# Performance work log

Measured on AMD Instinct MI355X. Metric: run time of the kernel, lower is better.

The kernel has to match this reference:

```python
"""Hybrid autoregressive decoder trunk, two layers: interleaved + parallel token mixing with a macaron SwiGLU channel mixer.

Layer pattern: even layers use dilated sliding-window attention (ALiBi) and multi-head latent attention as parallel head groups. These share one combined input projection and one output projection, and their outputs are concatenated. Odd layers use stick-breaking attention. Every layer is [0.5*SwiGLU] -> [token mixer] -> [0.5*SwiGLU], each sub-layer pre-RMSNormed, with plain residual adds. The trunk ends with one final RMSNorm.

Input x: (BATCH, SEQ, D_MODEL) float32. Output: (BATCH, SEQ, D_MODEL).
"""
import jax, jax.numpy as jnp
from jax import lax

D_MODEL = 1024
BATCH = 16
SEQ = 2048
DEPTH = 2

N_EVEN = (DEPTH + 1) // 2
N_ODD = DEPTH // 2
D_FF = 2816
NORM_EPS = 1e-6
BLOCK = 128

A_HEADS = 8
A_HEAD_DIM = 64
A_BRANCHES = ((128, 1), (512, 4), (2048, 16))
B_HEADS = 8
B_NOPE_DIM = 64
B_ROPE_DIM = 32
B_V_DIM = 64
B_Q_RANK = 256
B_KV_RANK = 128
ROPE_THETA = 10000.0
A_QKV = 3 * A_HEADS * A_HEAD_DIM
AB_IN = A_QKV + B_Q_RANK + B_KV_RANK + B_ROPE_DIM
AB_OUT = A_HEADS * A_HEAD_DIM + B_HEADS * B_V_DIM
C_HEADS = 16
C_HEAD_DIM = 64
C_IN = 3 * C_HEADS * C_HEAD_DIM
C_OUT = C_HEADS * C_HEAD_DIM


def rmsnorm(x, g):
    xf = x.astype(jnp.float32)
    y = xf * lax.rsqrt(jnp.mean(xf * xf, axis=-1, keepdims=True) + NORM_EPS)
    return (y * g.astype(jnp.float32)).astype(x.dtype)


def swiglu(x, w_gate, w_up, w_down):
    return (jax.nn.silu(x @ w_gate) * (x @ w_up)) @ w_down


def rope(x):
    s, dr = x.shape[1], x.shape[-1]
    inv = ROPE_THETA ** (-jnp.arange(0, dr, 2, dtype=jnp.float32) / dr)
    ang = jnp.arange(s, dtype=jnp.float32)[:, None] * inv[None, :]
    cos = jnp.cos(ang)[None, :, None, :]
    sin = jnp.sin(ang)[None, :, None, :]
    xf = x.astype(jnp.float32)
    x1, x2 = xf[..., : dr // 2], xf[..., dr // 2:]
    return jnp.concatenate([x1 * cos - x2 * sin, x1 * sin + x2 * cos], axis=-1).astype(x.dtype)


def dilated_branch(q, k, v, window, dilation, slopes):
    '''One (window, dilation) branch. Query t attends to keys t, t-d, ..., t-(window/d)*d (>= 0).
    Keys are gathered by stride: the sequence is split into d residue-class subsequences, and each query attends
    within its subsequence over a causal band of window/d + 1 entries (current + previous 128-block).
    q, k, v: (b, s, h, dh). Returns normalised output (b, s, h, dh) f32, row max m and row sum l (b, s, h) f32.'''
    b, s, h, dh = q.shape
    n_back = window // dilation
    L = s // dilation
    nb = -(-L // BLOCK)
    Lp = nb * BLOCK

    def to_sub(t):
        t = t.reshape(b, L, dilation, h, dh)
        t = jnp.pad(t, ((0, 0), (0, Lp - L), (0, 0), (0, 0), (0, 0)))
        return t.reshape(b, nb, BLOCK, dilation, h, dh)

    def band(t):
        prev = jnp.pad(t, ((0, 0), (1, 0), (0, 0), (0, 0), (0, 0), (0, 0)))[:, :-1]
        return jnp.concatenate([prev, t], axis=2)

    qs = to_sub(q)
    kb = band(to_sub(k))
    vb = band(to_sub(v)).astype(jnp.float32)
    sc = jnp.einsum('bnqrhd,bnkrhd->bnrhqk', qs, kb, preferred_element_type=jnp.float32) * dh ** -0.5
    qi = jnp.arange(BLOCK)[:, None]
    kk = jnp.arange(2 * BLOCK)[None, :]
    rel = qi + BLOCK - kk
    j_abs = jnp.arange(nb)[:, None, None] * BLOCK - BLOCK + kk[None]
    valid = (rel >= 0)[None] & (rel <= n_back)[None] & (j_abs >= 0)
    bias = -slopes[:, None, None] * (rel * dilation).astype(jnp.float32)[None]
    sc = jnp.where(valid[None, :, None, None], sc + bias[None, None, None], -jnp.inf)
    m = jnp.max(sc, axis=-1)
    p = jnp.exp(sc - m[..., None])
    l = jnp.sum(p, axis=-1)
    o = jnp.einsum('bnrhqk,bnkrhd->bnqrhd', p, vb)
    m = jnp.moveaxis(m, -1, 2)
    l = jnp.moveaxis(l, -1, 2)
    o = o / l[..., None]
    o = o.reshape(b, Lp, dilation, h, dh)[:, :L].reshape(b, s, h, dh)
    m = m.reshape(b, Lp, dilation, h)[:, :L].reshape(b, s, h)
    l = l.reshape(b, Lp, dilation, h)[:, :L].reshape(b, s, h)
    return o, m, l


def dilated_attention(q, k, v):
    '''LongNet mixture of dilations. The branch outputs are combined with weights proportional to their softmax denominators.'''
    slopes = 2.0 ** (-8.0 * jnp.arange(1, A_HEADS + 1, dtype=jnp.float32) / A_HEADS)
    outs = [dilated_branch(q, k, v, w, d, slopes) for (w, d) in A_BRANCHES]
    o_all = jnp.stack([o for o, _, _ in outs])
    m_all = jnp.stack([m for _, m, _ in outs])
    l_all = jnp.stack([l for _, _, l in outs])
    den = l_all * jnp.exp(m_all - jnp.max(m_all, axis=0, keepdims=True))
    alpha = den / jnp.sum(den, axis=0, keepdims=True)
    return jnp.sum(alpha[..., None] * o_all, axis=0)


def to_blocks(t):
    b, s = t.shape[0], t.shape[1]
    return jnp.moveaxis(t.reshape((b, s // BLOCK, BLOCK) + t.shape[2:]), 1, 0)


def from_blocks(t):
    t = jnp.moveaxis(t, 0, 1)
    return t.reshape((t.shape[0], t.shape[1] * t.shape[2]) + t.shape[3:])


def mla_attention(qn, qr, kn, kr, v):
    '''Causal softmax attention of MLA. The score is q_nope.k_nope + q_rope.k_rope, with k_rope shared by all heads.
    qn, kn: (b, s, h, 64); qr: (b, s, h, 32); kr: (b, s, 32); v: (b, s, h, 64).'''
    s = qn.shape[1]
    scale = (B_NOPE_DIM + B_ROPE_DIM) ** -0.5
    kpos = jnp.arange(s)
    vf = v.astype(jnp.float32)

    def one(args):
        qn_b, qr_b, idx = args
        sc = (jnp.einsum('bqhd,bkhd->bhqk', qn_b, kn, preferred_element_type=jnp.float32)
              + jnp.einsum('bqhd,bkd->bhqk', qr_b, kr, preferred_element_type=jnp.float32)) * scale
        qpos = idx * BLOCK + jnp.arange(BLOCK)
        sc = jnp.where(kpos[None, :] <= qpos[:, None], sc, -jnp.inf)
        p = jax.nn.softmax(sc, axis=-1)
        return jnp.einsum('bhqk,bkhd->bqhd', p, vf)

    out = lax.map(one, (to_blocks(qn), to_blocks(qr), jnp.arange(s // BLOCK)))
    return from_blocks(out)


def stick_breaking_attention(q, k, v):
    '''Strictly causal stick-breaking attention with beta = sigmoid(q.k/sqrt(d)).
    A[t,s] = beta[t,s] * prod_{s<j<t} (1 - beta[t,j]), computed in log space with a reverse cumulative sum.
    q, k, v: (b, s, h, dh).'''
    s, dh = q.shape[1], q.shape[-1]
    kpos = jnp.arange(s)
    vf = v.astype(jnp.float32)

    def one(args):
        q_b, idx = args
        z = jnp.einsum('bqhd,bkhd->bhqk', q_b, k, preferred_element_type=jnp.float32) * dh ** -0.5
        qpos = idx * BLOCK + jnp.arange(BLOCK)
        strict = kpos[None, :] < qpos[:, None]
        log1m = jnp.where(strict, -jax.nn.softplus(z), 0.0)
        later = lax.cumsum(log1m, axis=3, reverse=True) - log1m
        a = jnp.where(strict, jnp.exp(jax.nn.log_sigmoid(z) + later), 0.0)
        return jnp.einsum('bhqk,bkhd->bqhd', a, vf)

    out = lax.map(one, (to_blocks(q), jnp.arange(s // BLOCK)))
    return from_blocks(out)


def mixer_ab(h, w_in, q_norm_g, w_uq, kv_norm_g, w_ukv, w_out):
    '''Even-layer mixer. One combined input projection is split into A heads and B heads; their outputs are concatenated and passed through one output projection.'''
    b, s, _ = h.shape
    proj = h @ w_in
    a_qkv = proj[..., :A_QKV].reshape(b, s, 3, A_HEADS, A_HEAD_DIM)
    c_q = proj[..., A_QKV:A_QKV + B_Q_RANK]
    c_kv = proj[..., A_QKV + B_Q_RANK:A_QKV + B_Q_RANK + B_KV_RANK]
    k_rope = proj[..., A_QKV + B_Q_RANK + B_KV_RANK:]
    o_a = dilated_attention(a_qkv[:, :, 0], a_qkv[:, :, 1], a_qkv[:, :, 2])
    q = (rmsnorm(c_q, q_norm_g) @ w_uq).reshape(b, s, B_HEADS, B_NOPE_DIM + B_ROPE_DIM)
    kv = (rmsnorm(c_kv, kv_norm_g) @ w_ukv).reshape(b, s, B_HEADS, B_NOPE_DIM + B_V_DIM)
    qn, qr = q[..., :B_NOPE_DIM], rope(q[..., B_NOPE_DIM:])
    kn, vb = kv[..., :B_NOPE_DIM], kv[..., B_NOPE_DIM:]
    kr = rope(k_rope[:, :, None, :])[:, :, 0]
    o_b = mla_attention(qn, qr, kn, kr, vb)
    o = jnp.concatenate([o_a.reshape(b, s, A_HEADS * A_HEAD_DIM),
                         o_b.reshape(b, s, B_HEADS * B_V_DIM)], axis=-1).astype(h.dtype)
    return o @ w_out


def mixer_c(h, w_in, w_out):
    b, s, _ = h.shape
    qkv = (h @ w_in).reshape(b, s, 3, C_HEADS, C_HEAD_DIM)
    o = stick_breaking_attention(qkv[:, :, 0], qkv[:, :, 1], qkv[:, :, 2])
    return o.reshape(b, s, C_OUT).astype(h.dtype) @ w_out


def setup_inputs(seed: int = 0) -> dict:
    key = jax.random.key(seed)
    ks = jax.random.split(key, 16)
    f32 = jnp.float32

    def nrm(k, shape, fan_in):
        return jax.random.normal(k, shape, f32) * fan_in ** -0.5

    def gain(k, shape):
        return 1.0 + 0.02 * jax.random.normal(k, shape, f32)

    return {
        'x': jax.random.normal(ks[0], (BATCH, SEQ, D_MODEL), f32),
        'ffn_norm_g': gain(ks[1], (DEPTH, 2, D_MODEL)),
        'mix_norm_g': gain(ks[2], (DEPTH, D_MODEL)),
        'ffn_w_gate': nrm(ks[3], (DEPTH, 2, D_MODEL, D_FF), D_MODEL),
        'ffn_w_up': nrm(ks[4], (DEPTH, 2, D_MODEL, D_FF), D_MODEL),
        'ffn_w_down': nrm(ks[5], (DEPTH, 2, D_FF, D_MODEL), D_FF),
        'ab_w_in': nrm(ks[6], (N_EVEN, D_MODEL, AB_IN), D_MODEL),
        'mla_q_norm_g': gain(ks[7], (N_EVEN, B_Q_RANK)),
        'mla_w_uq': nrm(ks[8], (N_EVEN, B_Q_RANK, B_HEADS * (B_NOPE_DIM + B_ROPE_DIM)), B_Q_RANK),
        'mla_kv_norm_g': gain(ks[9], (N_EVEN, B_KV_RANK)),
        'mla_w_ukv': nrm(ks[10], (N_EVEN, B_KV_RANK, B_HEADS * (B_NOPE_DIM + B_V_DIM)), B_KV_RANK),
        'ab_w_out': nrm(ks[11], (N_EVEN, AB_OUT, D_MODEL), AB_OUT),
        'sb_w_in': nrm(ks[12], (N_ODD, D_MODEL, C_IN), D_MODEL),
        'sb_w_out': nrm(ks[13], (N_ODD, C_OUT, D_MODEL), C_OUT),
        'final_norm_g': gain(ks[14], (D_MODEL,)),
    }


def reference(x, ffn_norm_g, mix_norm_g, ffn_w_gate, ffn_w_up, ffn_w_down, ab_w_in, mla_q_norm_g,
              mla_w_uq, mla_kv_norm_g, mla_w_ukv, ab_w_out, sb_w_in, sb_w_out, final_norm_g):
    for i in range(DEPTH):
        x = x + 0.5 * swiglu(rmsnorm(x, ffn_norm_g[i, 0]), ffn_w_gate[i, 0], ffn_w_up[i, 0], ffn_w_down[i, 0])
        h = rmsnorm(x, mix_norm_g[i])
        if i % 2 == 0:
            e = i // 2
            x = x + mixer_ab(h, ab_w_in[e], mla_q_norm_g[e], mla_w_uq[e], mla_kv_norm_g[e], mla_w_ukv[e], ab_w_out[e])
        else:
            o = i // 2
            x = x + mixer_c(h, sb_w_in[o], sb_w_out[o])
        x = x + 0.5 * swiglu(rmsnorm(x, ffn_norm_g[i, 1]), ffn_w_gate[i, 1], ffn_w_up[i, 1], ffn_w_down[i, 1])
    return rmsnorm(x, final_norm_g)
```

## Files before the change

kernel.hip:

```cpp
#include <hip/hip_runtime.h>
#include <hip/hip_cooperative_groups.h>
#include <cstdio>
#include <cstdint>
namespace cg = cooperative_groups;

__device__ __forceinline__ int opaque_tid() { int t = threadIdx.x; asm volatile("" : "+v"(t)); return t; }
namespace pg8 {
#define PG8_LAS __attribute__((address_space(3)))
typedef unsigned short bf16_t;
typedef short bf16x8 __attribute__((ext_vector_type(8)));
typedef float f32x4 __attribute__((ext_vector_type(4)));
typedef unsigned u32x4 __attribute__((ext_vector_type(4)));
constexpr int BM = 256, BK = 64, HALF = 128, HTB = HALF * BK * 2  , STAGE_BYTES = 8 * HTB, NXCD = 8, WGM = 8;

__host__ __device__ __forceinline__ int lds_byte(int r, int c) { const int st = (r >> 4) * 2 + (c >> 5), rr = r & 15, cc = c & 31, ob = rr * 64 + cc * 2; return st * 1024 + (ob ^ (((ob >> 9) & 1) << 5)); }
__host__ __device__ __forceinline__ void stage_rc(int b, int& R, int& C) { const int st = b / 1024, sb = b % 1024, swz = sb ^ (((sb >> 9) & 1) << 5); R = (st >> 1) * 16 + swz / 64; C = (st & 1) * 32 + (swz % 64) / 2; }
__host__ __device__ __forceinline__ int perm32(int rho) { const int n = rho >> 4, i = rho & 15; return 8 * (i >> 2) + 4 * n + (i & 3); }

struct Unit { int pm, pn; };
struct Gemm { const bf16_t* A; const bf16_t* Bt; int M, N, K; };

struct StaticOrder {
    int nM, nN, nwg, G, c;
    __host__ __device__ void init(int M, int N, int G_, int c_) { nM = M / BM; nN = N / BM; nwg = nM * nN; G = G_; c = c_; }
// ... 509 lines not shown
        pv_tile<64>(o, (lds_cptr)(buf + L::KB), pf, lane);
        }
        if (MODE == 1) {
            float w = lrun;
#pragma unroll
            for (int sh = 1; sh < 32; sh <<= 1) w = fmaxf(w, __shfl_xor(w, sh));
            w = (w > 0.f) ? 0.f : 1000.f;
            wminR = __builtin_bit_cast(float, __builtin_amdgcn_readfirstlane(__builtin_bit_cast(int, w)));
            if (lane == 0) ((float*)(shm + L::TOTAL))[(it & 1) * 8 + wid] = wminR;
        }
    };
    for (int it = 0; it < nt && !done; it += 2) {
        ATT_STEP(it, kr0A, kr1A, vrA)
        if (done) break;
        ATT_STEP(it + 1, kr0B, kr1B, vrB)
    }
#undef ATT_STEP
#undef ATT_TILE
#undef ATT_FETCH
    float scl = 1.0f;
    if (MODE == 0) { const float lt = lrun + __shfl_xor(lrun, 32); scl = 1.0f / lt; }
    store_o(o, scl, O + (size_t)qpos * ldo, hi);
}

__device__ __forceinline__ void sb_unit_big(const bf16_t* Q, const bf16_t* K, const bf16_t* V, int ld, bf16_t* O, int ldo, int qb, char* shm, int maxch) {
    constexpr int KS = 144, KSUB = 64 * KS, KB = 4 * KSUB, VSUB = 8192, BUF = KB + 4 * VSUB, TOTAL = 2 * BUF;
    const int tid = opaque_tid(), lane = tid & 63, r32 = lane & 31, hi = lane >> 5; const int wid = __builtin_amdgcn_readfirstlane(tid >> 6);
    const float sc = 0.125f * kLog2e;
    const int qpos = qb * 256 + wid * 32 + r32;
    bf16x8 qf[4];
#pragma unroll
    for (int s = 0; s < 4; ++s) qf[s] = *(const bf16x8*)(Q + (size_t)qpos * ld + s * 16 + hi * 8);
    const int lkey = tid >> 3, lch = tid & 7;
    const int koff = lkey * KS + lch * 16, voff = KB + (lch >> 2) * 4096 + lkey * 64 + (lch & 3) * 16;
    f32x16 o[2]; o[0] = f32x16{}; o[1] = f32x16{};
    float carry = 1.f; bool wsat = false;
    u32x4 kr[4], vr[4];
#define SBB_FETCH(c) do { const size_t cb_ = (size_t)(c) * 256 + lkey; \
        _Pragma("unroll") for (int i = 0; i < 4; ++i) { kr[i] = *(const u32x4*)(K + (cb_ + 64 * i) * ld + lch * 8); vr[i] = *(const u32x4*)(V + (cb_ + 64 * i) * ld + lch * 8); } } while (0)
    auto sub_compute = [&](int kbase, const char* kt, const char* vt) __attribute__((always_inline)) {
        f32x16 p0 = f32x16{}, p1 = f32x16{};
        const char* kp = kt + r32 * KS + hi * 16;
#pragma unroll
        for (int s = 0; s < 4; ++s) {
            const bf16x8 a0 = *(const bf16x8*)(kp + s * 32), a1 = *(const bf16x8*)(kp + 32 * KS + s * 32);
            p0 = __builtin_amdgcn_mfma_f32_32x32x16_bf16(a0, qf[s], p0, 0, 0, 0);
            p1 = __builtin_amdgcn_mfma_f32_32x32x16_bf16(a1, qf[s], p1, 0, 0, 0);
        }
        f32x16 om0, om1;
#pragma unroll
        for (int r = 0; r < 16; ++r) {
            const float e0 = __builtin_amdgcn_exp2f(-fmaxf(p0[r] * sc, -100.f)), e1 = __builtin_amdgcn_exp2f(-fmaxf(p1[r] * sc, -100.f));
            const float s0 = __builtin_amdgcn_rcpf(1.0f + e0), s1 = __builtin_amdgcn_rcpf(1.0f + e1);
            om0[r] = e0 * s0; om1[r] = e1 * s1; p0[r] = s0; p1[r] = s1;
        }
        if (kbase + 63 >= qb * 256 + wid * 32) {
#pragma unroll
            for (int r = 0; r < 16; ++r) { const int key = kbase + crow(r, hi);
                if (key >= qpos) { om0[r] = 1.f; p0[r] = 0.f; } if (key + 32 >= qpos) { om1[r] = 1.f; p1[r] = 0.f; } }
        }
        float gs[8], og[8];
#pragma unroll
        for (int g = 0; g < 4; ++g) { gs[g] = (om0[4 * g] * om0[4 * g + 1]) * (om0[4 * g + 2] * om0[4 * g + 3]); gs[4 + g] = (om1[4 * g] * om1[4 * g + 1]) * (om1[4 * g + 2] * om1[4 * g + 3]); }
#pragma unroll
        for (int g = 0; g < 8; ++g) og[g] = __shfl_xor(gs[g], 32);
        float suf = carry;
#pragma unroll
        for (int g = 7; g >= 0; --g) {
            const float T = suf * (hi == 0 ? og[g] : 1.f);
            f32x16& om = (g < 4) ? om0 : om1; f32x16& pp = (g < 4) ? p0 : p1; const int b = 4 * (g & 3);
            const float l3 = T, l2 = l3 * om[b + 3], l1 = l2 * om[b + 2], l0 = l1 * om[b + 1];
            pp[b + 3] *= l3; pp[b + 2] *= l2; pp[b + 1] *= l1; pp[b] *= l0;
            suf *= gs[g] * og[g];
        }
        carry = suf;
        bf16x8 pf[4]; pf[0] = packp(p0, 0); pf[1] = packp(p0, 8); pf[2] = packp(p1, 0); pf[3] = packp(p1, 8);
        pv_tile<64>(o, (lds_cptr)vt, pf, lane);
        wsat = !__any(carry > 0.f);
    };
    const int nch = (qb + 1 < maxch) ? qb + 1 : maxch;
    SBB_FETCH(qb);
    for (int it = 0; it < nch; ++it) {
        char* buf = shm + (it & 1) * BUF;
#pragma unroll
        for (int i = 0; i < 4; ++i) { *(u32x4*)(buf + i * KSUB + koff) = kr[i]; *(u32x4*)(buf + i * VSUB + voff) = vr[i]; }
        __syncthreads();
        if (it > 0) {
            const float* fl = (const float*)(shm + TOTAL) + ((it - 1) & 1) * 8;
            const float mnr = fminf(fminf(fminf(fl[0], fl[1]), fminf(fl[2], fl[3])), fminf(fminf(fl[4], fl[5]), fminf(fl[6], fl[7])));
            if (mnr > 0.5f) break;
        }
        if (it + 1 < nch) SBB_FETCH(qb - it - 1);
        const int cbase = (qb - it) * 256;
#pragma unroll 1
        for (int sub = 3; sub >= 0; --sub) {
            const int kbase = cbase + 64 * sub;
            if (!(kbase > qb * 256 + wid * 32 + 31) && !wsat) sub_compute(kbase, buf + sub * KSUB, buf + KB + sub * VSUB);
        }
        if (lane == 0) ((float*)(shm + TOTAL))[(it & 1) * 8 + wid] = wsat ? 1.f : 0.f;
    }
#undef SBB_FETCH
    store_o(o, 1.0f, O + (size_t)qpos * ldo, hi);
    __syncthreads();
}

__device__ __forceinline__ void sb_wave_unit(const bf16_t* Q, const bf16_t* K, const bf16_t* V, int ld, bf16_t* O, int ldo, int q0, char* wl, int lane) {
    const int r32 = lane & 31, hi = lane >> 5;
    const float sc = 0.125f * kLog2e;
    const int qpos = q0 + r32;
    bf16x8 qf[4];
#pragma unroll
    for (int s = 0; s < 4; ++s) qf[s] = *(const bf16x8*)(Q + (size_t)qpos * ld + s * 16 + hi * 8);
    f32x16 o[2]; o[0] = f32x16{}; o[1] = f32x16{};
    float carry = 1.f;
#define SBW_LOAD(j, KF, VR) do { const size_t kb_ = (size_t)(j) * 32; \
        _Pragma("unroll") for (int s = 0; s < 4; ++s) KF[s] = *(const bf16x8*)(K + (kb_ + r32) * ld + s * 16 + hi * 8); \
        _Pragma("unroll") for (int c4 = 0; c4 < 4; ++c4) VR[c4] = *(const u32x4*)(V + (kb_ + (lane >> 3) + 8 * c4) * ld + (lane & 7) * 8); } while (0)
#define SBW_TILE(j, KF, VR) do { const int kbase = (j) * 32; \
        asm volatile("s_waitcnt lgkmcnt(0)" ::: "memory"); \
        _Pragma("unroll") for (int c4 = 0; c4 < 4; ++c4) { const int key = (lane >> 3) + 8 * c4, ch = lane & 7; \
            *(u32x4*)(wl + (ch >> 2) * 2048 + key * 64 + (ch & 3) * 16) = VR[c4]; } \
        f32x16 p = f32x16{}; \
        _Pragma("unroll") for (int s = 0; s < 4; ++s) p = __builtin_amdgcn_mfma_f32_32x32x16_bf16(KF[s], qf[s], p, 0, 0, 0); \
        f32x16 om; \
        _Pragma("unroll") for (int r = 0; r < 16; ++r) { \
            const float e = __builtin_amdgcn_exp2f(-fmaxf(p[r] * sc, -100.f)); const float sg = __builtin_amdgcn_rcpf(1.0f + e); \
            om[r] = e * sg; p[r] = sg; } \
        if (kbase + 31 >= q0) { \
            _Pragma("unroll") for (int r = 0; r < 16; ++r) { if (kbase + crow(r, hi) >= qpos) { om[r] = 1.f; p[r] = 0.f; } } } \
        float gs[4], og[4]; \
        _Pragma("unroll") for (int g = 0; g < 4; ++g) gs[g] = (om[4 * g] * om[4 * g + 1]) * (om[4 * g + 2] * om[4 * g + 3]); \
        _Pragma("unroll") for (int g = 0; g < 4; ++g) og[g] = __shfl_xor(gs[g], 32); \
        float suf = carry; \
        _Pragma("unroll") for (int g = 3; g >= 0; --g) { \
            const float T = suf * (hi == 0 ? og[g] : 1.f); const int b = 4 * g; \
            const float l3 = T, l2 = l3 * om[b + 3], l1 = l2 * om[b + 2], l0 = l1 * om[b + 1]; \
            p[b + 3] *= l3; p[b + 2] *= l2; p[b + 1] *= l1; p[b] *= l0; \
            suf *= gs[g] * og[g]; } \
        carry = suf; \
        bf16x8 pf[2]; pf[0] = packp(p, 0); pf[1] = packp(p, 8); \
        asm volatile("s_waitcnt lgkmcnt(0)" ::: "memory"); \
        pv_tile<32>(o, (lds_cptr)wl, pf, lane); } while (0)
    bf16x8 kfA[4], kfB[4], kfC[4]; u32x4 vrA[4], vrB[4], vrC[4];
    int j = (q0 + 30) >> 5;
#define SBW_CL(x) ((x) < 0 ? 0 : (x))
    SBW_LOAD(j, kfA, vrA);
    SBW_LOAD(SBW_CL(j - 1), kfB, vrB);
    for (;;) {
        SBW_LOAD(SBW_CL(j - 2), kfC, vrC);
        SBW_TILE(j, kfA, vrA);
        if (j < 1 || !__any(carry > 0.f)) break;
        SBW_LOAD(SBW_CL(j - 3), kfA, vrA);
        SBW_TILE(j - 1, kfB, vrB);
        if (j < 2 || !__any(carry > 0.f)) break;
        SBW_LOAD(SBW_CL(j - 4), kfB, vrB);
        SBW_TILE(j - 2, kfC, vrC);
        if (j < 3 || !__any(carry > 0.f)) break;
        j -= 3;
    }
#undef SBW_CL
#undef SBW_LOAD
#undef SBW_TILE
    asm volatile("s_waitcnt lgkmcnt(0)" ::: "memory");
    store_o(o, 1.0f, O + (size_t)qpos * ldo, hi);
}

__device__ __forceinline__ void dil_unit(const bf16_t* QKV, float* scr, bf16_t* O, int b, int h, int blk, char* shm) {
    const int tid = opaque_tid(), lane = tid & 63, r32 = lane & 31, hi = lane >> 5; const int wid = __builtin_amdgcn_readfirstlane(tid >> 6);
    const int T0 = blk * 512; const size_t rb = (size_t)b * 2048;
    const bf16_t* Qh = QKV + h * 64; const bf16_t* Kh = QKV + 512 + h * 64; const bf16_t* Vh = QKV + 1024 + h * 64;
    const float sc = 0.125f * kLog2e, slope2 = __builtin_amdgcn_exp2f(-(float)(h + 1)) * kLog2e;
    char* wl = shm + wid * 4096;
    float* sO = scr; float* sM = scr + 512 * 64; float* sL = sM + 512;
#pragma unroll 1
    for (int br = 0; br < 3; ++br) {
        const int lg = 2 * br, d = 1 << lg;
        const float sl = slope2 * (float)d;
#pragma unroll 1
        for (int rep = 0; rep < 2; ++rep) {
            const int k = wid + 8 * rep, res = k & (d - 1), c = k >> lg, tq0 = T0 + res + d * 32 * c;
            const int tq = tq0 + d * r32;
            bf16x8 qf[4];
#pragma unroll
            for (int s = 0; s < 4; ++s) qf[s] = *(const bf16x8*)(Qh + (rb + tq) * 1536 + s * 16 + hi * 8);
            f32x16 o[2]; o[0] = f32x16{}; o[1] = f32x16{};
            float mrun = -1e30f, lrun = 0.f;
#define DIL_LOAD(kt, KF, VR) do { int ktv_ = (kt); asm volatile("" : "+s"(ktv_)); const int ik0_ = -128 + 32 * ktv_; \
                int tk_ = tq0 + d * (ik0_ + r32); tk_ = tk_ < 0 ? 0 : tk_; \
                _Pragma("unroll") for (int s = 0; s < 4; ++s) KF[s] = *(const bf16x8*)(Kh + (rb + tk_) * 1536 + s * 16 + hi * 8); \
                _Pragma("unroll") for (int c4 = 0; c4 < 4; ++c4) { const int key_ = (lane >> 3) + 8 * c4; int tv_ = tq0 + d * (ik0_ + key_); tv_ = tv_ < 0 ? 0 : tv_; \
                    VR[c4] = *(const u32x4*)(Vh + (rb + tv_) * 1536 + (lane & 7) * 8); } } while (0)
#define DIL_TILE(kt, KF, VR) do { int ktw_ = (kt); asm volatile("" : "+s"(ktw_)); const int ik0 = -128 + 32 * ktw_; \
                asm volatile("s_waitcnt lgkmcnt(0)" ::: "memory"); \
                _Pragma("unroll") for (int c4 = 0; c4 < 4; ++c4) { const int key = (lane >> 3) + 8 * c4, ch = lane & 7; \
                    *(u32x4*)(wl + (ch >> 2) * 2048 + key * 64 + (ch & 3) * 16) = VR[c4]; } \
                f32x16 p = f32x16{}; \
                _Pragma("unroll") for (int s = 0; s < 4; ++s) p = __builtin_amdgcn_mfma_f32_32x32x16_bf16(KF[s], qf[s], p, 0, 0, 0); \
                _Pragma("unroll") for (int r = 0; r < 16; ++r) { \
                    const int key = crow(r, hi), rel = r32 - (ik0 + key); \
                    const bool valid = (rel >= 0) && (rel <= 128) && (tq0 + d * (ik0 + key) >= 0); \
                    const float s2 = p[r] * sc - sl * (float)rel; \
                    p[r] = valid ? s2 : -INFINITY; } \
                float rm = max16(p); rm = fmaxf(rm, __shfl_xor(rm, 32)); \
                const float mn = fmaxf(mrun, rm), f = __builtin_amdgcn_exp2f(mrun - mn); mrun = mn; \
                _Pragma("unroll") for (int r = 0; r < 16; ++r) p[r] = __builtin_amdgcn_exp2f(p[r] - mn); \
                lrun = lrun * f + sum16(p); \
                _Pragma("unroll") for (int r = 0; r < 16; ++r) { o[0][r] *= f; o[1][r] *= f; } \
                bf16x8 pf[2]; pf[0] = packp(p, 0); pf[1] = packp(p, 8); \
                asm volatile("s_waitcnt lgkmcnt(0)" ::: "memory"); \
                pv_tile<32>(o, (lds_cptr)wl, pf, lane); } while (0)
#define DIL_LIVE(kt) (tq0 + d * (-128 + 32 * (kt) + 31) >= 0)
            bf16x8 kfA[4], kfB[4], kfC[4]; u32x4 vrA[4], vrB[4], vrC[4];
            DIL_LOAD(4, kfA, vrA);
            DIL_LOAD(3, kfB, vrB);
            DIL_LOAD(2, kfC, vrC);
            DIL_TILE(4, kfA, vrA);
            if (DIL_LIVE(3)) {
                DIL_LOAD(1, kfA, vrA);
                DIL_TILE(3, kfB, vrB);
                if (DIL_LIVE(2)) {
                    DIL_LOAD(0, kfB, vrB);
                    DIL_TILE(2, kfC, vrC);
                    if (DIL_LIVE(1)) {
                        DIL_TILE(1, kfA, vrA);
                        if (DIL_LIVE(0)) DIL_TILE(0, kfB, vrB);
                    }
                }
            }
#undef DIL_LIVE
#undef DIL_LOAD
#undef DIL_TILE
            float lt = lrun + __shfl_xor(lrun, 32);
            const int ti = tq - T0;
            float* so = sO + (size_t)ti * 64;
            if (br > 0) {
                const float ms = sM[ti], ls = sL[ti];
                const float mn = fmaxf(ms, mrun), fs = __builtin_amdgcn_exp2f(ms - mn), fb = __builtin_amdgcn_exp2f(mrun - mn);
                lt = lt * fb + ls * fs; mrun = mn;
#pragma unroll
                for (int d0 = 0; d0 < 2; ++d0)
#pragma unroll
                    for (int g = 0; g < 4; ++g) { const f32x4 st = *(const f32x4*)(so + d0 * 32 + g * 8 + hi * 4);
#pragma unroll
                        for (int j = 0; j < 4; ++j) o[d0][4 * g + j] = o[d0][4 * g + j] * fb + st[j] * fs; }
            }
            if (br < 2) {
#pragma unroll
                for (int d0 = 0; d0 < 2; ++d0)
#pragma unroll
                    for (int g = 0; g < 4; ++g) *(f32x4*)(so + d0 * 32 + g * 8 + hi * 4) = (f32x4){o[d0][4 * g], o[d0][4 * g + 1], o[d0][4 * g + 2], o[d0][4 * g + 3]};
                if (hi == 0) { sM[ti] = mrun; sL[ti] = lt; }
            } else {
                store_o(o, 1.0f / lt, O + (rb + tq) * 1024 + h * 64, hi);
            }
        }
        __threadfence_block();
        __syncthreads();
    }
}
#undef ATT_LAS
}

typedef unsigned short bf16_t;
typedef float f32x4 __attribute__((ext_vector_type(4)));
typedef unsigned u32x4 __attribute__((ext_vector_type(4)));
typedef unsigned u32x2 __attribute__((ext_vector_type(2)));
constexpr int M_TOK = 32768, DM = 1024, DFF = 2816, SEQ = 2048;
constexpr int NTHR = 512;
constexpr size_t MiB = 1u << 20;
constexpr size_t WS_ROPE = 0;
constexpr size_t WS_SS   = 1 * MiB;
constexpr size_t WS_SSQ  = 3 * MiB;
constexpr size_t WS_SSKV = 4 * MiB;
constexpr size_t WS_BAR  = 5 * MiB;
constexpr size_t WS_W    = 8 * MiB;
constexpr size_t SZ_WGU = (size_t)5632 * 1024 * 2, SZ_WD = (size_t)1024 * 2816 * 2;
constexpr size_t WS_WGU0 = WS_W;
constexpr size_t WS_WIN0 = WS_W + 4 * (SZ_WGU + SZ_WD);
constexpr size_t WS_WUQ  = WS_WIN0 + (size_t)2048 * 1024 * 2;
constexpr size_t WS_WUKV = WS_WUQ + (size_t)768 * 256 * 2;
constexpr size_t WS_WOUT0 = WS_WUKV + (size_t)1024 * 128 * 2;
constexpr size_t WS_WIN1 = WS_WOUT0 + (size_t)1024 * 1024 * 2;
constexpr size_t WS_WOUT1 = WS_WIN1 + (size_t)3072 * 1024 * 2;
constexpr size_t WS_WEND = WS_WOUT1 + (size_t)1024 * 1024 * 2;
constexpr size_t WS_XB   = 96 * MiB;
constexpr size_t WS_DIL  = 472 * MiB;
constexpr size_t WS_BIG  = 160 * MiB;
constexpr size_t WS_H    = WS_BIG;
constexpr size_t WS_AQKV = WS_BIG;
constexpr size_t WS_CQ   = WS_AQKV + 96 * MiB;
constexpr size_t WS_CKV  = WS_CQ + 16 * MiB;
constexpr size_t WS_QM   = WS_CKV + 8 * MiB;
constexpr size_t WS_KM   = WS_QM + 48 * MiB;
constexpr size_t WS_VM   = WS_KM + 48 * MiB;
constexpr size_t WS_O0   = WS_VM + 32 * MiB;
constexpr size_t WS_END0 = WS_O0 + 64 * MiB;
constexpr size_t WS_QKV1 = WS_BIG;
constexpr size_t WS_O1   = WS_QKV1 + 192 * MiB;
constexpr size_t WS_END1 = WS_O1 + 64 * MiB;
constexpr size_t WS_NEED = 512 * MiB;
static_assert(WS_WEND <= WS_XB && WS_END0 <= WS_NEED && WS_END1 <= WS_NEED && WS_H + (size_t)M_TOK * DFF * 2 <= WS_NEED, "d_ws map");
constexpr size_t DIL_SCR_BYTES = (512 * 64 + 1024) * 4;
static_assert(WS_DIL >= WS_END0 && WS_DIL + 256 * DIL_SCR_BYTES <= WS_NEED, "dilated state after the layer-0 mixer buffers");
constexpr int LDS_BYTES = 131072 + 18432;

struct Args {
    const float* x; const float* ffn_norm_g; const float* mix_norm_g; const float* w_gate; const float* w_up; const float* w_down;
    const float* ab_w_in; const float* q_norm_g; const float* w_uq; const float* kv_norm_g; const float* w_ukv; const float* ab_w_out;
    const float* sb_w_in; const float* sb_w_out; const float* final_g; float* out; unsigned char* ws; int ph_lo, ph_hi;
};

__device__ __forceinline__ unsigned f2bf(float f) { unsigned u = __builtin_bit_cast(unsigned, f); return (u + 0x7fffu + ((u >> 16) & 1u)) >> 16; }
__device__ __forceinline__ unsigned pk2(float lo, float hi) { return f2bf(lo) | (f2bf(hi) << 16); }
__device__ __forceinline__ float wave_sum(float v) {
#pragma unroll
    for (int o = 1; o < 64; o <<= 1) v += __shfl_xor(v, o);
    return v;
}
template <int MAP> __device__ __forceinline__ int wrow(int n) {
    if (MAP == 0) return n;
    return (n >> 7) * 256 + (n & 127) + (MAP == 2 ? 128 : 0);
}
__device__ __forceinline__ unsigned pkh2(float lo, float hi) { typedef _Float16 h2_ __attribute__((ext_vector_type(2))); if (!RES_FP16) return pk2(lo, hi); h2_ v = {(_Float16)lo, (_Float16)hi}; return __builtin_bit_cast(unsigned, v); }
template <int MAP, bool F16> __device__ __forceinline__ void tr_item(const float* W, int K, int N, bf16_t* WT, const float* gain, float* scr, int item, int lane) {
    const int nblk = N / 32, kb = item / nblk, nb = item % nblk, k0 = 64 * kb, n0 = 32 * nb;
    float wv[32];
    const float gl = gain ? gain[k0 + lane] : 1.0f;
#pragma unroll
    for (int i = 0; i < 32; ++i) { const int kk = 2 * i + (lane >> 5); wv[i] = W[(size_t)(k0 + kk) * N + n0 + (lane & 31)]; }
#pragma unroll
    for (int i = 0; i < 32; ++i) { const int kk = 2 * i + (lane >> 5);
        const float g0 = __builtin_bit_cast(float, __builtin_amdgcn_readlane(__builtin_bit_cast(int, gl), 2 * i)), g1 = __builtin_bit_cast(float, __builtin_amdgcn_readlane(__builtin_bit_cast(int, gl), 2 * i + 1));
        scr[kk * 33 + (lane & 31)] = wv[i] * ((lane >> 5) ? g1 : g0); }
    asm volatile("s_waitcnt lgkmcnt(0)" ::: "memory");
    const int c = lane & 7;
#pragma unroll
    for (int j = 0; j < 4; ++j) { const int n = (lane >> 3) + 8 * j; const float* s = scr + (8 * c) * 33 + n;
        u32x4 o; if (F16) { o.x = pkh2(s[0 * 33], s[1 * 33]); o.y = pkh2(s[2 * 33], s[3 * 33]); o.z = pkh2(s[4 * 33], s[5 * 33]); o.w = pkh2(s[6 * 33], s[7 * 33]); }
        else { o.x = pk2(s[0 * 33], s[1 * 33]); o.y = pk2(s[2 * 33], s[3 * 33]); o.z = pk2(s[4 * 33], s[5 * 33]); o.w = pk2(s[6 * 33], s[7 * 33]); }
        *(u32x4*)(WT + (size_t)wrow<MAP>(n0 + n) * K + k0 + 8 * c) = o; }
    asm volatile("s_waitcnt lgkmcnt(0)" ::: "memory");
}

struct TrP { const float* W; const float* gain; bf16_t* WT; int K, N, map, item; };
__device__ __forceinline__ void tr_load(const TrP& p, int lane, float (&wv)[32], float& gl) {
    const int nblk = p.N / 32, kb = p.item / nblk, nb = p.item % nblk, k0 = 64 * kb, n0 = 32 * nb;
    gl = p.gain ? p.gain[k0 + lane] : 1.0f;
#pragma unroll
    for (int i = 0; i < 32; ++i) { const int kk = 2 * i + (lane >> 5); wv[i] = p.W[(size_t)(k0 + kk) * p.N + n0 + (lane & 31)]; }
}
__device__ __forceinline__ void tr_store(const TrP& p, int lane, const float (&wv)[32], float gl, float* scr) {
    const int nblk = p.N / 32, kb = p.item / nblk, nb = p.item % nblk, k0 = 64 * kb, n0 = 32 * nb;
#pragma unroll
    for (int i = 0; i < 32; ++i) { const int kk = 2 * i + (lane >> 5);
        const float g0 = __builtin_bit_cast(float, __builtin_amdgcn_readlane(__builtin_bit_cast(int, gl), 2 * i)), g1 = __builtin_bit_cast(float, __builtin_amdgcn_readlane(__builtin_bit_cast(int, gl), 2 * i + 1));
        scr[kk * 33 + (lane & 31)] = wv[i] * ((lane >> 5) ? g1 : g0); }
    asm volatile("s_waitcnt lgkmcnt(0)" ::: "memory");
    const int c = lane & 7;
#pragma unroll
    for (int j = 0; j < 4; ++j) { const int n = (lane >> 3) + 8 * j; const float* s = scr + (8 * c) * 33 + n;
        u32x4 o; o.x = pkh2(s[0 * 33], s[1 * 33]); o.y = pkh2(s[2 * 33], s[3 * 33]); o.z = pkh2(s[4 * 33], s[5 * 33]); o.w = pkh2(s[6 * 33], s[7 * 33]);
        const int nn = n0 + n; const int rowd = (p.map == 0) ? nn : (nn >> 7) * 256 + (nn & 127) + (p.map == 2 ? 128 : 0);
        *(u32x4*)(p.WT + (size_t)rowd * p.K + k0 + 8 * c) = o; }
    asm volatile("s_waitcnt lgkmcnt(0)" ::: "memory");
}

__device__ __forceinline__ void grid_bar(unsigned* bar, unsigned nblk, unsigned& gen) {
    asm volatile("s_waitcnt vmcnt(0)" ::: "memory");
    __syncthreads();
    gen += 1u;
    if (threadIdx.x == 0) {
        __builtin_amdgcn_fence(__ATOMIC_RELEASE, "agent");
        asm volatile("s_waitcnt vmcnt(0)" ::: "memory");
        const unsigned target = gen * nblk;
        const unsigned old = __hip_atomic_fetch_add(bar, 1u, __ATOMIC_RELAXED, __HIP_MEMORY_SCOPE_AGENT);
        unsigned* flag = bar + 64;
        if (old + 1u == target) __hip_atomic_store(flag, gen, __ATOMIC_RELAXED, __HIP_MEMORY_SCOPE_AGENT);
        else { unsigned spins = 0; while (__hip_atomic_load(flag, __ATOMIC_RELAXED, __HIP_MEMORY_SCOPE_AGENT) < gen) { __builtin_amdgcn_s_sleep(2); if (++spins > (1u << 24)) break; } }
        __builtin_amdgcn_fence(__ATOMIC_ACQUIRE, "agent");
        asm volatile("s_waitcnt vmcnt(0)" ::: "memory");
    }
    __syncthreads();
}

__global__ void __launch_bounds__(NTHR, 2) mk_fwd(Args a) {
    extern __shared__ __attribute__((aligned(16))) unsigned char lds[];
    cg::grid_group grid = cg::this_grid();
    const int G = gridDim.x, bid = blockIdx.x;
    unsigned char* ws = a.ws;
    float* rope = (float*)(ws + WS_ROPE); float* ss = (float*)(ws + WS_SS); float* ssq = (float*)(ws + WS_SSQ); float* sskv = (float*)(ws + WS_SSKV);
    bf16_t* XB = (bf16_t*)(ws + WS_XB); bf16_t* H = (bf16_t*)(ws + WS_H);
    PG8_LAS unsigned char* glds = (PG8_LAS unsigned char*)lds;
    int ph = 0;
    unsigned* gbar = (unsigned*)(ws + WS_BAR); unsigned gen = 0u;
#ifndef PROBE_REPEAT
#define PROBE_REPEAT -1
#endif
#define PHASE_BEGIN if (ph >= a.ph_lo && ph < a.ph_hi) { for (int rep_ = (ph == PROBE_REPEAT ? 2 : 1); rep_ > 0; --rep_) {
#define PHASE_END(dosync_) } if ((dosync_) && ph + 1 < a.ph_hi) { if (a.ph_lo > 1000000) grid.sync(); grid_bar(gbar, (unsigned)G, gen); } } ++ph;

    PHASE_BEGIN
    {
        const int tid = opaque_tid(), lane = tid & 63, wave = __builtin_amdgcn_readfirstlane(tid >> 6);
        float* scr = (float*)(lds + wave * 16384);
        const int gw = bid * 8 + wave, NGW = G * 8;
        constexpr int I_GU = 16 * 88, I_D = 44 * 32, I_IN0 = 16 * 61, I_UQ = 4 * 24, I_UKV = 2 * 32, I_O = 16 * 32, I_IN1 = 16 * 96;
        constexpr int NITEMS = 4 * (2 * I_GU + I_D) + I_IN0 + I_UQ + I_UKV + I_O + I_IN1 + I_O;
        auto get_item = [&](int it) __attribute__((always_inline)) -> TrP {
            TrP p; int r = it;
            if (r < 4 * (2 * I_GU + I_D)) {
                const int f = r / (2 * I_GU + I_D); r -= f * (2 * I_GU + I_D);
                bf16_t* wgu = (bf16_t*)(ws + WS_WGU0 + f * (SZ_WGU + SZ_WD)); bf16_t* wd = (bf16_t*)(ws + WS_WGU0 + f * (SZ_WGU + SZ_WD) + SZ_WGU);
                const float* g = a.ffn_norm_g + f * 1024;
                if (r < I_GU) p = TrP{a.w_gate + (size_t)f * 1024 * 2816, g, wgu, 1024, 2816, 1, r};
                else if (r < 2 * I_GU) p = TrP{a.w_up + (size_t)f * 1024 * 2816, g, wgu, 1024, 2816, 2, r - I_GU};
                else p = TrP{a.w_down + (size_t)f * 2816 * 1024, nullptr, wd, 2816, 1024, 0, r - 2 * I_GU};
                return p;
            }
            r -= 4 * (2 * I_GU + I_D);
            if (r < I_IN0) return TrP{a.ab_w_in, a.mix_norm_g, (bf16_t*)(ws + WS_WIN0), 1024, 1952, 0, r}; r -= I_IN0;
            if (r < I_UQ) return TrP{a.w_uq, a.q_norm_g, (bf16_t*)(ws + WS_WUQ), 256, 768, 0, r}; r -= I_UQ;
            if (r < I_UKV) return TrP{a.w_ukv, a.kv_norm_g, (bf16_t*)(ws + WS_WUKV), 128, 1024, 0, r}; r -= I_UKV;
            if (r < I_O) return TrP{a.ab_w_out, nullptr, (bf16_t*)(ws + WS_WOUT0), 1024, 1024, 0, r}; r -= I_O;
            if (r < I_IN1) return TrP{a.sb_w_in, a.mix_norm_g + 1024, (bf16_t*)(ws + WS_WIN1), 1024, 3072, 0, r}; r -= I_IN1;
            return TrP{a.sb_w_out, nullptr, (bf16_t*)(ws + WS_WOUT1), 1024, 1024, 0, r};
        };
        if (gw < NITEMS) {
            TrP cur = get_item(gw); float wv[32], gl; tr_load(cur, lane, wv, gl);
            for (int it = gw; it < NITEMS; it += NGW) {
                const int itn = (it + NGW < NITEMS) ? it + NGW : it;
                const TrP nxt = get_item(itn); float wn[32], gn; tr_load(nxt, lane, wn, gn);
                tr_store(cur, lane, wv, gl, scr);
                cur = nxt; gl = gn;
#pragma unroll
                for (int i = 0; i < 32; ++i) wv[i] = wn[i];
            }
        }
        { u32x4* z = (u32x4*)(ws + WS_WIN0 + (size_t)1952 * 1024 * 2); const int nz = 96 * 1024 * 2 / 16;
          for (int i = bid * NTHR + tid; i < nz; i += G * NTHR) z[i] = u32x4{0u, 0u, 0u, 0u}; }
        for (int i = bid * NTHR + tid; i < 2048 * 16; i += G * NTHR) {
            const int pos = i >> 4, fi = i & 15; double inv = 1.0;
            for (int q = 0; q < fi; ++q) inv *= 0.5623413251903491;
            const double rev = (double)pos * inv * 0.15915494309189535; const double fr = rev - (double)(long long)rev;
            const float ang = (float)(fr * 6.283185307179586);
            float sv, cv; sincosf(ang, &sv, &cv);
            rope[pos * 32 + fi] = cv; rope[pos * 32 + 16 + fi] = sv;
        }
        for (int m0 = gw; m0 < M_TOK; m0 += 4 * NGW) {
            f32x4 v[4][4];
#pragma unroll
            for (int q = 0; q < 4; ++q)
#pragma unroll
                for (int j = 0; j < 4; ++j) v[q][j] = ((const f32x4*)(a.x + (size_t)(m0 + q * NGW) * 1024) + lane)[64 * j];
#pragma unroll
            for (int q = 0; q < 4; ++q) { const int m = m0 + q * NGW; float s = 0.f;
                unsigned long long* o8 = (unsigned long long*)(XB + (size_t)m * 1024) + lane;
#pragma unroll
                for (int j = 0; j < 4; ++j) { const f32x4 w = v[q][j]; s += (w[0] * w[0] + w[1] * w[1]) + (w[2] * w[2] + w[3] * w[3]);
                    o8[64 * j] = (unsigned long long)pkh2(w[0], w[1]) | ((unsigned long long)pkh2(w[2], w[3]) << 32); }
                s = wave_sum(s);
                if (lane < 16) ss[(size_t)m * 16 + lane] = (lane == 0) ? s : 0.f; }
        }
        __syncthreads();
    }
    PHASE_END(true)

#define GEMM_PHASE(EPI, E, Aptr, Bptr, Nn, Kk) do { int kk_ = (Kk), nn_ = (Nn); asm volatile("" : "+s"(kk_), "+s"(nn_)); pg8::Gemm g_{(const bf16_t*)(Aptr), (const bf16_t*)(Bptr), M_TOK, nn_, kk_}; pg8::StaticOrder S_; S_.init(M_TOK, nn_, G, bid); \
        pg8::gemm_phase<EPI, pg8::StaticOrder, true, true>(glds, g_, S_, E); } while (0)

#pragma unroll 1
    for (int layer = 0; layer < 2; ++layer) {
#pragma unroll 1
        for (int half = 0; half < 2; ++half) {
            const int f = layer * 2 + half;
            const bf16_t* wgu = (const bf16_t*)(ws + WS_WGU0 + f * (SZ_WGU + SZ_WD)); const bf16_t* wd = (const bf16_t*)(ws + WS_WGU0 + f * (SZ_WGU + SZ_WD) + SZ_WGU);
            PHASE_BEGIN
            { pg8::EpiGU E{ss, H}; GEMM_PHASE(pg8::EpiGU, E, XB, wgu, 5632, 1024); }
            PHASE_END(true)
            PHASE_BEGIN
                        { if (f == 0) { pg8::EpiResidT<true> E{a.x, XB, ss, (rep_ == 2) ? 0.f : 0.5f, (float*)(lds + 131072)}; GEMM_PHASE(pg8::EpiResidT<true>, E, H, wd, 1024, 2816); }
              else { pg8::EpiResidT<false> E{a.x, XB, ss, (rep_ == 2) ? 0.f : 0.5f, (float*)(lds + 131072)}; GEMM_PHASE(pg8::EpiResidT<false>, E, H, wd, 1024, 2816); } }
            PHASE_END(true)
            if (half == 1) continue;
            if (layer == 0) {
                bf16_t* AQKV = (bf16_t*)(ws + WS_AQKV); bf16_t* CQ = (bf16_t*)(ws + WS_CQ); bf16_t* CKV = (bf16_t*)(ws + WS_CKV);
                bf16_t* QM = (bf16_t*)(ws + WS_QM); bf16_t* KM = (bf16_t*)(ws + WS_KM); bf16_t* VM = (bf16_t*)(ws + WS_VM); bf16_t* O0 = (bf16_t*)(ws + WS_O0);
                PHASE_BEGIN
                { pg8::EpiInAB E{ss, AQKV, CQ, CKV, KM, ssq, sskv, rope}; GEMM_PHASE(pg8::EpiInAB, E, XB, ws + WS_WIN0, 2048, 1024); }
                PHASE_END(true)
                PHASE_BEGIN
                { pg8::EpiUQ E{ssq, QM, rope}; GEMM_PHASE(pg8::EpiUQ, E, CQ, ws + WS_WUQ, 768, 256); }
                { pg8::EpiUKV E{sskv, KM, VM}; GEMM_PHASE(pg8::EpiUKV, E, CKV, ws + WS_WUKV, 1024, 128); }
                __syncthreads();
                for (int u = bid; u < 512; u += G) {
                    const int blk = u & 3, h = (u >> 2) & 7, b = u >> 5;
                    att::dil_unit(AQKV, (float*)(ws + WS_DIL + (size_t)bid * DIL_SCR_BYTES), O0, b, h, blk, (char*)lds);
                }
                PHASE_END(true)
                PHASE_BEGIN
                for (int i = 0; i < 4; ++i) {
                    const int v = bid + i * G; if (v >= 1024) break;
                    const int c = v & 255, rnd = v >> 8, bh = c >> 1, s = c & 1;
                    const int qb = (rnd == 0) ? s : (rnd == 1) ? 7 - s : (rnd == 2) ? 2 + s : 5 - s;
                    const int b = bh >> 3, h = bh & 7; const size_t rb = (size_t)b * 2048;
                    att::attn_unit<96, 0>(QM + rb * 768 + h * 96, 768, KM + rb * 768 + h * 96, 768, VM + rb * 512 + h * 64, 512, O0 + rb * 1024 + 512 + h * 64, 1024, qb, (char*)lds,
                                          0.10206207261596575f * att::kLog2e);
                }
                __syncthreads();
                PHASE_END(true)
                PHASE_BEGIN
                { pg8::EpiResidT<false> E{a.x, XB, ss, (rep_ == 2) ? 0.f : 1.0f, (float*)(lds + 131072)}; GEMM_PHASE(pg8::EpiResidT<false>, E, O0, ws + WS_WOUT0, 1024, 1024); }
                PHASE_END(true)
            } else {
                bf16_t* QKV = (bf16_t*)(ws + WS_QKV1); bf16_t* O1 = (bf16_t*)(ws + WS_O1);
                PHASE_BEGIN
                { pg8::EpiScale E{ss, QKV, 3072}; GEMM_PHASE(pg8::EpiScale, E, XB, ws + WS_WIN1, 3072, 1024); }
                PHASE_END(true)
                PHASE_BEGIN
                {
                    const int tid = opaque_tid(), lane = tid & 63, wave = __builtin_amdgcn_readfirstlane(tid >> 6);
                    for (int bh = bid; bh < 256; bh += G) {
                        const int b = bh >> 4, h = bh & 15; const size_t rb = (size_t)b * 2048;
                        for (int rnd = 7; rnd >= 0; --rnd)
                            att::sb_wave_unit(QKV + rb * 3072 + h * 64, QKV + rb * 3072 + 1024 + h * 64, QKV + rb * 3072 + 2048 + h * 64, 3072, O1 + rb * 1024 + h * 64, 1024, (rnd * 8 + wave) * 32, (char*)lds + wave * 4096, lane);
                    }
                }
                __syncthreads();
                PHASE_END(true)
                PHASE_BEGIN
                { pg8::EpiResidT<false> E{a.x, XB, ss, (rep_ == 2) ? 0.f : 1.0f, (float*)(lds + 131072)}; GEMM_PHASE(pg8::EpiResidT<false>, E, O1, ws + WS_WOUT1, 1024, 1024); }
                PHASE_END(true)
            }
        }
    }
    PHASE_BEGIN
    {
        const int tid = opaque_tid(), lane = tid & 63, wave = __builtin_amdgcn_readfirstlane(tid >> 6);
        const int gw = bid * 8 + wave, NGW = G * 8;
        f32x4 gv[4];
#pragma unroll
        for (int j = 0; j < 4; ++j) gv[j] = ((const f32x4*)a.final_g + lane)[64 * j];
        for (int m0 = gw; m0 < M_TOK; m0 += 4 * NGW) {
            u32x2 v[4][4]; float sq[4];
#pragma unroll
            for (int q = 0; q < 4; ++q) { const int m = m0 + q * NGW; sq[q] = (lane < 16) ? ss[(size_t)m * 16 + lane] : 0.f;
#pragma unroll
                for (int j = 0; j < 4; ++j) v[q][j] = ((const u32x2*)(XB + (size_t)m * 1024) + lane)[64 * j]; }
#pragma unroll
            for (int q = 0; q < 4; ++q) { const int m = m0 + q * NGW; const float rs = __builtin_amdgcn_rsqf(wave_sum(sq[q]) * (1.0f / 1024.0f) + 1e-6f);
                f32x4* xr = (f32x4*)(a.out + (size_t)m * 1024) + lane;
#pragma unroll
                for (int j = 0; j < 4; ++j) xr[64 * j] = pg8::unpk4h(v[q][j]) * rs * gv[j]; }
        }
    }
    PHASE_END(false)
#undef PHASE_BEGIN
#undef PHASE_END
#undef GEMM_PHASE
}

extern "C" void kernel_launch(void* const* d_in, const int* in_sizes, int n_in, void* d_out, int out_size, void* d_ws, size_t ws_size, hipStream_t stream) {
    static int grid = 0;
    if (grid == 0) {
        if (n_in != 15 || in_sizes[0] != M_TOK * DM || out_size != M_TOK * DM || ws_size < WS_NEED) {
            fprintf(stderr, "kernel_launch: unexpected shapes (n_in %d in0 %d out %d ws %zu)\n", n_in, n_in > 0 ? in_sizes[0] : -1, out_size, ws_size); grid = -1; return; }
        int dev = 0, cus = 0, per_cu = 0;
        (void)hipGetDevice(&dev); (void)hipDeviceGetAttribute(&cus, hipDeviceAttributeMultiprocessorCount, dev);
        if (hipFuncSetAttribute((const void*)mk_fwd, hipFuncAttributeMaxDynamicSharedMemorySize, LDS_BYTES) != hipSuccess) { fprintf(stderr, "kernel_launch: hipFuncSetAttribute failed\n"); grid = -1; return; }
        if (hipOccupancyMaxActiveBlocksPerMultiprocessor(&per_cu, (const void*)mk_fwd, NTHR, LDS_BYTES) != hipSuccess || per_cu < 1) { fprintf(stderr, "kernel_launch: occupancy query failed (%d)\n", per_cu); per_cu = 1; }
        (void)hipGetLastError();
        grid = cus * 1;
        if (grid <= 0) grid = 256;
    }
    if (grid < 0) return;
    Args a{};
    a.x = (const float*)d_in[0]; a.ffn_norm_g = (const float*)d_in[1]; a.mix_norm_g = (const float*)d_in[2]; a.w_gate = (const float*)d_in[3]; a.w_up = (const float*)d_in[4]; a.w_down = (const float*)d_in[5];
    a.ab_w_in = (const float*)d_in[6]; a.q_norm_g = (const float*)d_in[7]; a.w_uq = (const float*)d_in[8]; a.kv_norm_g = (const float*)d_in[9]; a.w_ukv = (const float*)d_in[10]; a.ab_w_out = (const float*)d_in[11];
    a.sb_w_in = (const float*)d_in[12]; a.sb_w_out = (const float*)d_in[13]; a.final_g = (const float*)d_in[14]; a.out = (float*)d_out; a.ws = (unsigned char*)d_ws;
    a.ph_lo = 0; a.ph_hi = 1000;
    if (hipMemsetAsync((char*)d_ws + WS_BAR, 0, 512, stream) != hipSuccess) { fprintf(stderr, "kernel_launch: memset of the barrier words failed\n"); return; }
    void* args[] = {&a};
    hipError_t e = hipLaunchCooperativeKernel((const void*)mk_fwd, dim3(grid), dim3(NTHR), args, LDS_BYTES, stream);
    if (e != hipSuccess) fprintf(stderr, "kernel_launch: cooperative launch failed: %s (grid %d)\n", hipGetErrorString(e), grid);
}
```

Measured before the change: 3.335 ms.

## Replace flat grid barrier with hierarchical per-XCD two-level barrier

Swaps the single-counter grid barrier used between phases for a two-level barrier. Blocks first arrive on a counter for their own XCD, and the last arriver from each XCD then arrives on a top-level counter. Per-XCD block counts are discovered once at startup and cached in LDS. This cuts contention on one global atomic word and cross-die traffic during the many phase syncs, at the cost of more atomics, extra LDS, a larger barrier memset, and a timeout escape path that could silently break synchronisation.

```diff
diff --git a/kernel.hip b/kernel.hip
--- a/kernel.hip
+++ b/kernel.hip
@@ -835,7 +835,7 @@
 static_assert(WS_WEND <= WS_XB && WS_END0 <= WS_NEED && WS_END1 <= WS_NEED && WS_H + (size_t)M_TOK * DFF * 2 <= WS_NEED, "d_ws map");
 constexpr size_t DIL_SCR_BYTES = (512 * 64 + 1024) * 4;
 static_assert(WS_DIL >= WS_END0 && WS_DIL + 256 * DIL_SCR_BYTES <= WS_NEED, "dilated state after the layer-0 mixer buffers");
-constexpr int LDS_BYTES = 131072 + 18432;
+constexpr int LDS_BYTES = 131072 + 18432 + 64;
 
 struct Args {
     const float* x; const float* ffn_norm_g; const float* mix_norm_g; const float* w_gate; const float* w_up; const float* w_down;
@@ -896,6 +896,75 @@
         const int nn = n0 + n; const int rowd = (p.map == 0) ? nn : (nn >> 7) * 256 + (nn & 127) + (p.map == 2 ? 128 : 0);
         *(u32x4*)(p.WT + (size_t)rowd * p.K + k0 + 8 * c) = o; }
     asm volatile("s_waitcnt lgkmcnt(0)" ::: "memory");
+}
+
+#define LAS __attribute__((address_space(3)))
+#define XB_TMO      128
+#define XB_XCNT(j)  (256  + 64 * (j))
+#define XB_XSUB(j)  (1280 + 64 * (j))
+#define XB_XGEN(j)  (2304 + 64 * (j))
+#define XB_TOP      3328
+#define XB_TOPGEN   3392
+#define XCD_BAR_WORDS 3456
+#define XB_SPIN_CAP (1u << 18)
+
+__device__ __forceinline__ unsigned xb_ld(unsigned* p)              { return __hip_atomic_load(p, __ATOMIC_RELAXED, __HIP_MEMORY_SCOPE_AGENT); }
+__device__ __forceinline__ unsigned xb_add(unsigned* p, unsigned v) { return __hip_atomic_fetch_add(p, v, __ATOMIC_RELAXED, __HIP_MEMORY_SCOPE_AGENT); }
+__device__ __forceinline__ unsigned xb_xcc_id() { return (unsigned)__builtin_amdgcn_s_getreg((3 << 11) | 20) & 0xFu; }
+#define XB_SPIN(cond, bar) do { unsigned _sp = 0; while (cond) { __builtin_amdgcn_s_sleep(1); \
+    if ((++_sp & 255u) == 0u) { if (xb_ld(&(bar)[XB_TMO])) break; if (_sp > XB_SPIN_CAP) { atomicAdd(&(bar)[XB_TMO], 1u); break; } } } } while (0)
+
+struct XcdBarrier {
+    unsigned* bar; unsigned x;
+    volatile LAS unsigned* st;
+};
+
+__device__ __forceinline__ XcdBarrier xcd_barrier_post(unsigned* bar, volatile LAS unsigned* st) {
+    XcdBarrier b; b.bar = bar; b.x = xb_xcc_id(); b.st = st;
+    if (threadIdx.x == 0) (void)xb_add(&bar[XB_XCNT(b.x)], 1u);
+    return b;
+}
+__device__ __forceinline__ void xcd_barrier_complete(unsigned* bar, unsigned x, unsigned& nloc, unsigned& nx) {
+    const unsigned G = gridDim.x * gridDim.y * gridDim.z;
+    unsigned sum, cnt, mine, sp = 0u;
+    for (;;) {
+        sum = 0u; cnt = 0u; mine = 0u;
+#pragma unroll
+        for (unsigned j = 0; j < 16; ++j) { const unsigned c = xb_ld(&bar[XB_XCNT(j)]); sum += c; cnt += (c > 0u) ? 1u : 0u; mine = (j == x) ? c : mine; }
+        if (sum == G) break;
+        __builtin_amdgcn_s_sleep(1);
+        if ((++sp & 255u) == 0u) { if (xb_ld(&bar[XB_TMO])) break; if (sp > XB_SPIN_CAP) { atomicAdd(&bar[XB_TMO], 1u); break; } }
+    }
+    nloc = mine > 0u ? mine : 1u; nx = cnt > 0u ? cnt : 1u;
+}
+
+__device__ __forceinline__ void xcd_barrier(const XcdBarrier& b) {
+    asm volatile("s_waitcnt vmcnt(0)" ::: "memory");
+    __syncthreads();
+    if (threadIdx.x == 0) {
+        unsigned* bar = b.bar;
+        __builtin_amdgcn_s_waitcnt(0);
+        unsigned nloc = b.st[0], nx = b.st[1];
+        if (nloc == 0u) { xcd_barrier_complete(bar, b.x, nloc, nx); b.st[0] = nloc; b.st[1] = nx; }
+        const unsigned old = xb_add(&bar[XB_XSUB(b.x)], 1u);
+        const unsigned gen = old / nloc;
+        if (old + 1u == (gen + 1u) * nloc) {
+            __builtin_amdgcn_fence(__ATOMIC_RELEASE, "agent");
+            asm volatile("s_waitcnt vmcnt(0)" ::: "memory");
+            const unsigned og = xb_add(&bar[XB_TOP], 1u);
+            const unsigned tg = og / nx;
+            if (og + 1u == (tg + 1u) * nx) xb_add(&bar[XB_TOPGEN], 1u);
+            else XB_SPIN(xb_ld(&bar[XB_TOPGEN]) == tg, bar);
+            __builtin_amdgcn_fence(__ATOMIC_ACQUIRE, "agent");
+            xb_add(&bar[XB_XGEN(b.x)], 1u);
+            asm volatile("s_waitcnt vmcnt(0)" ::: "memory");
+        } else {
+            XB_SPIN(xb_ld(&bar[XB_XGEN(b.x)]) == gen, bar);
+            __builtin_amdgcn_fence(__ATOMIC_ACQUIRE, "agent");
+            asm volatile("s_waitcnt vmcnt(0)" ::: "memory");
+        }
+    }
+    __syncthreads();
 }
 
 __device__ __forceinline__ void grid_bar(unsigned* bar, unsigned nblk, unsigned& gen) {
@@ -925,12 +994,16 @@
     bf16_t* XB = (bf16_t*)(ws + WS_XB); bf16_t* H = (bf16_t*)(ws + WS_H);
     PG8_LAS unsigned char* glds = (PG8_LAS unsigned char*)lds;
     int ph = 0;
-    unsigned* gbar = (unsigned*)(ws + WS_BAR); unsigned gen = 0u;
+    unsigned* gbar = (unsigned*)(ws + WS_BAR); unsigned gen = 0u; (void)gen;
+    volatile LAS unsigned* xst = (volatile LAS unsigned*)((LAS unsigned char*)lds + 131072 + 18432);
+    if (threadIdx.x < 2) xst[threadIdx.x] = 0u;
+    __syncthreads();
+    const XcdBarrier xbar = xcd_barrier_post(gbar, xst);
 #ifndef PROBE_REPEAT
 #define PROBE_REPEAT -1
 #endif
 #define PHASE_BEGIN if (ph >= a.ph_lo && ph < a.ph_hi) { for (int rep_ = (ph == PROBE_REPEAT ? 2 : 1); rep_ > 0; --rep_) {
-#define PHASE_END(dosync_) } if ((dosync_) && ph + 1 < a.ph_hi) { if (a.ph_lo > 1000000) grid.sync(); grid_bar(gbar, (unsigned)G, gen); } } ++ph;
+#define PHASE_END(dosync_) } if ((dosync_) && ph + 1 < a.ph_hi) { if (a.ph_lo > 1000000) grid.sync(); xcd_barrier(xbar); } } ++ph;
 
     PHASE_BEGIN
     {
@@ -1111,7 +1184,7 @@
     a.ab_w_in = (const float*)d_in[6]; a.q_norm_g = (const float*)d_in[7]; a.w_uq = (const float*)d_in[8]; a.kv_norm_g = (const float*)d_in[9]; a.w_ukv = (const float*)d_in[10]; a.ab_w_out = (const float*)d_in[11];
     a.sb_w_in = (const float*)d_in[12]; a.sb_w_out = (const float*)d_in[13]; a.final_g = (const float*)d_in[14]; a.out = (float*)d_out; a.ws = (unsigned char*)d_ws;
     a.ph_lo = 0; a.ph_hi = 1000;
-    if (hipMemsetAsync((char*)d_ws + WS_BAR, 0, 512, stream) != hipSuccess) { fprintf(stderr, "kernel_launch: memset of the barrier words failed\n"); return; }
+    if (hipMemsetAsync((char*)d_ws + WS_BAR, 0, 16384, stream) != hipSuccess) { fprintf(stderr, "kernel_launch: memset of the barrier words failed\n"); return; }
     void* args[] = {&a};
     hipError_t e = hipLaunchCooperativeKernel((const void*)mk_fwd, dim3(grid), dim3(NTHR), args, LDS_BYTES, stream);
     if (e != hipSuccess) fprintf(stderr, "kernel_launch: cooperative launch failed: %s (grid %d)\n", hipGetErrorString(e), grid);
```

Result: no change. 3.276 ms (-1.8%).
